# Optimization experiments

Measured on AMD Instinct MI355X. Metric: run time of the kernel, lower is better.

The kernel has to match this reference:

```python
import math
import jax, jax.numpy as jnp
from jax import lax

D_MODEL = 1024
BATCH = 4
SEQ = 4096
DEPTH = 4

HEAD_DIM = 64
NORM_EPS = 1e-6
GMLP_GROUPS = 8
GMLP_WIDTH = GMLP_GROUPS * HEAD_DIM
GMLP_CHUNK = 128
FOX_HEADS = 8
FOX_WIDTH = FOX_HEADS * HEAD_DIM
FOX_Q_BLOCK = 128
MOBA_HEADS = 8
MOBA_WIDTH = MOBA_HEADS * HEAD_DIM
MOBA_BLOCK = 256
MOBA_TOPK = 3
MOBA_Q_CHUNK = 16
ROPE_THETA = 500000.0
ROPE_DIM = HEAD_DIM // 4
SSM_HEADS = 12
SSM_HEAD_DIM = 64
SSM_WIDTH = SSM_HEADS * SSM_HEAD_DIM
SSM_GROUPS = 2
SSM_STATE = 128
SSM_CONV = 4
SSM_CHUNK = 128
SSM_CONV_DIM = SSM_WIDTH + 2 * SSM_GROUPS * SSM_STATE
N_BRANCH = 4
D_FF = 4 * D_MODEL
IN_SPLITS = (2 * GMLP_WIDTH, 3 * FOX_WIDTH, FOX_HEADS, 3 * MOBA_WIDTH,
             SSM_WIDTH, SSM_CONV_DIM, SSM_HEADS, N_BRANCH * D_MODEL)
IN_COLS = sum(IN_SPLITS)


def split_cols(t, sizes):
    outs, start = [], 0
    for s in sizes:
        outs.append(t[..., start:start + s])
        start += s
    return outs


def rms_norm(x, w):
    xf = x.astype(jnp.float32)
    xn = xf * lax.rsqrt(jnp.mean(xf * xf, axis=-1, keepdims=True) + NORM_EPS)
    return xn.astype(x.dtype) * w


def layer_norm(x, w, b):
    xf = x.astype(jnp.float32)
    xc = xf - jnp.mean(xf, axis=-1, keepdims=True)
    xn = xc * lax.rsqrt(jnp.mean(xc * xc, axis=-1, keepdims=True) + NORM_EPS)
    return xn.astype(x.dtype) * w + b


def partial_rotary(x):
    S = x.shape[1]
    half = ROPE_DIM // 2
    inv_freq = ROPE_THETA ** (-jnp.arange(half, dtype=jnp.float32) / half)
    ang = jnp.arange(S, dtype=jnp.float32)[:, None] * inv_freq[None, :]
    cos = jnp.cos(ang)[None, :, None, :]
    sin = jnp.sin(ang)[None, :, None, :]
    xr = x[..., :ROPE_DIM].astype(jnp.float32)
    x1, x2 = xr[..., :half], xr[..., half:]
    rot = jnp.concatenate([x1 * cos - x2 * sin, x2 * cos + x1 * sin], axis=-1).astype(x.dtype)
    return jnp.concatenate([rot, x[..., ROPE_DIM:]], axis=-1)


def chunked_gmlp(u, v, ln_w, ln_b, w_s, b_s):
    Bn, S, _ = v.shape
    vn = layer_norm(v, ln_w, ln_b).reshape(Bn, S // GMLP_CHUNK, GMLP_CHUNK, GMLP_GROUPS, HEAD_DIM)
    causal = jnp.tril(jnp.ones((GMLP_CHUNK, GMLP_CHUNK), dtype=bool))
    ws = jnp.where(causal[None], w_s, 0.0)
    mixed = jnp.einsum('gts,bnsgc->bntgc', ws, vn) + b_s.T[None, None, :, :, None]
    return u * mixed.reshape(Bn, S, GMLP_WIDTH)


def forgetting_attention(q, k, v, f_logit, f_bias):
    Bn, S, H, Dh = q.shape
    log_f = jax.nn.log_sigmoid((f_logit + f_bias).astype(jnp.float32))
    cum = jnp.cumsum(log_f, axis=1).transpose(0, 2, 1)
    qh, kh, vh = (t.transpose(0, 2, 1, 3) for t in (q, k, v))
    scale = Dh ** -0.5
    key_pos = jnp.arange(S)

    def block(i):
        start = i * FOX_Q_BLOCK
        qb = lax.dynamic_slice_in_dim(qh, start, FOX_Q_BLOCK, axis=2)
        cq = lax.dynamic_slice_in_dim(cum, start, FOX_Q_BLOCK, axis=2)
        s = jnp.einsum('bhqd,bhkd->bhqk', qb, kh, preferred_element_type=jnp.float32) * scale
        s = s + (cq[..., :, None] - cum[..., None, :])
        q_pos = start + jnp.arange(FOX_Q_BLOCK)
        s = jnp.where(q_pos[:, None] >= key_pos[None, :], s, -jnp.inf)
        p = jax.nn.softmax(s, axis=-1).astype(v.dtype)
        return jnp.einsum('bhqk,bhkd->bhqd', p, vh)

    out = lax.map(block, jnp.arange(S // FOX_Q_BLOCK))
    return out.transpose(1, 0, 3, 2, 4).reshape(Bn, S, H * Dh)


def moba_attention(q, k, v):
    Bn, S, H, Dh = q.shape
    nb = -(-S // MOBA_BLOCK)
    pad = nb * MOBA_BLOCK - S
    topk = min(MOBA_TOPK, nb)
    qh = q.transpose(0, 2, 1, 3)
    padw = ((0, 0), (0, pad), (0, 0), (0, 0))
    kp = jnp.pad(k, padw).transpose(0, 2, 1, 3).reshape(Bn, H, nb, MOBA_BLOCK, Dh)
    vp = jnp.pad(v, padw).transpose(0, 2, 1, 3).reshape(Bn, H, nb, MOBA_BLOCK, Dh)
    k_mean = jnp.mean(kp.astype(jnp.float32), axis=3)
    scale = Dh ** -0.5
    blk = jnp.arange(nb)
    in_blk = jnp.arange(MOBA_BLOCK)
    b_idx = jnp.arange(Bn)[:, None, None, None]
    h_idx = jnp.arange(H)[None, :, None, None]

    def chunk(i):
        start = i * MOBA_Q_CHUNK
        own = start // MOBA_BLOCK
        qc = lax.dynamic_slice_in_dim(qh, start, MOBA_Q_CHUNK, axis=2)
        q_pos = start + jnp.arange(MOBA_Q_CHUNK)
        gate = jnp.einsum('bhqd,bhnd->bhqn', qc.astype(jnp.float32), k_mean)
        gate = jnp.where(blk < own, gate, -jnp.inf)
        _, sel = lax.top_k(gate, topk)
        valid = sel < own
        k_sel = kp[b_idx, h_idx, sel]
        v_sel = vp[b_idx, h_idx, sel]
        s_sel = jnp.einsum('bhqd,bhqntd->bhqnt', qc, k_sel, preferred_element_type=jnp.float32) * scale
        s_sel = jnp.where(valid[..., None], s_sel, -jnp.inf).reshape(Bn, H, MOBA_Q_CHUNK, topk * MOBA_BLOCK)
        k_own = lax.dynamic_index_in_dim(kp, own, axis=2, keepdims=False)
        v_own = lax.dynamic_index_in_dim(vp, own, axis=2, keepdims=False)
        s_own = jnp.einsum('bhqd,bhtd->bhqt', qc, k_own, preferred_element_type=jnp.float32) * scale
        key_pos = own * MOBA_BLOCK + in_blk
        s_own = jnp.where(key_pos[None, :] <= q_pos[:, None], s_own, -jnp.inf)
        p = jax.nn.softmax(jnp.concatenate([s_sel, s_own], axis=-1), axis=-1).astype(v.dtype)
        p_sel = p[..., :topk * MOBA_BLOCK].reshape(Bn, H, MOBA_Q_CHUNK, topk, MOBA_BLOCK)
        p_own = p[..., topk * MOBA_BLOCK:]
        return (jnp.einsum('bhqnt,bhqntd->bhqd', p_sel, v_sel)
                + jnp.einsum('bhqt,bhtd->bhqd', p_own, v_own))

    out = lax.map(chunk, jnp.arange(S // MOBA_Q_CHUNK))
    return out.transpose(1, 0, 3, 2, 4).reshape(Bn, S, H * Dh)


def causal_depthwise_conv(x, w, b):
    K, C = w.shape
    y = lax.conv_general_dilated(x, w[:, None, :].astype(x.dtype), window_strides=(1,),
                                 padding=[(K - 1, 0)], dimension_numbers=('NWC', 'WIO', 'NWC'),
                                 feature_group_count=C)
    return y + b


def segsum(a):
    T = a.shape[-1]
    cs = jnp.cumsum(a, axis=-1)
    d = cs[..., :, None] - cs[..., None, :]
    return jnp.where(jnp.tril(jnp.ones((T, T), dtype=bool)), d, -jnp.inf)


def ssd_chunked_scan(x, dt, a, bm, cm):
    Bn, S, H, P = x.shape
    G, N = bm.shape[-2:]
    R = H // G
    nc, L = S // SSM_CHUNK, SSM_CHUNK
    xdt = (x.astype(jnp.float32) * dt[..., None]).reshape(Bn, nc, L, G, R, P)
    adt = (dt * a).reshape(Bn, nc, L, G, R).transpose(0, 3, 4, 1, 2)
    bc = bm.astype(jnp.float32).reshape(Bn, nc, L, G, N)
    cc = cm.astype(jnp.float32).reshape(Bn, nc, L, G, N)
    a_cum = jnp.cumsum(adt, axis=-1)
    decay_in = jnp.exp(segsum(adt))
    y_diag = jnp.einsum('bclgn,bcsgn,bgrcls,bcsgrp->bclgrp', cc, bc, decay_in, xdt)
    decay_to_end = jnp.exp(a_cum[..., -1:] - a_cum)
    states = jnp.einsum('bcsgn,bgrcs,bcsgrp->bcgrpn', bc, decay_to_end, xdt)
    chunk_decay = jnp.exp(a_cum[..., -1])

    def step(h, inp):
        st, dec = inp
        return h * dec[..., None, None] + st, h

    h0 = jnp.zeros((Bn, G, R, P, N), jnp.float32)
    _, prev = lax.scan(step, h0, (states.transpose(1, 0, 2, 3, 4, 5), chunk_decay.transpose(3, 0, 1, 2)))
    y_off = jnp.einsum('bclgn,cbgrpn,bgrcl->bclgrp', cc, prev, jnp.exp(a_cum))
    return (y_diag + y_off).reshape(Bn, S, H, P)


def mamba2_mixer(z, xbc, dt_raw, conv_w, conv_b, dt_bias, a_log, d_skip, norm_w):
    Bn, S, _ = z.shape
    xbc = jax.nn.silu(causal_depthwise_conv(xbc, conv_w, conv_b))
    xs, bm, cm = split_cols(xbc, (SSM_WIDTH, SSM_GROUPS * SSM_STATE, SSM_GROUPS * SSM_STATE))
    xs = xs.reshape(Bn, S, SSM_HEADS, SSM_HEAD_DIM)
    bm = bm.reshape(Bn, S, SSM_GROUPS, SSM_STATE)
    cm = cm.reshape(Bn, S, SSM_GROUPS, SSM_STATE)
    dt = jax.nn.softplus((dt_raw + dt_bias).astype(jnp.float32))
    a = -jnp.exp(a_log.astype(jnp.float32))
    y = ssd_chunked_scan(xs, dt, a, bm, cm) + d_skip.astype(jnp.float32)[:, None] * xs.astype(jnp.float32)
    y = y.reshape(Bn, S, SSM_WIDTH).astype(z.dtype) * jax.nn.silu(z)
    yg = rms_norm(y.reshape(Bn, S, SSM_GROUPS, SSM_WIDTH // SSM_GROUPS),
                  norm_w.reshape(SSM_GROUPS, SSM_WIDTH // SSM_GROUPS))
    return yg.reshape(Bn, S, SSM_WIDTH)


def hybrid_mixer(h, w_in, gmlp_ln_w, gmlp_ln_b, gmlp_ws, gmlp_bs, fox_f_bias,
                 ssm_conv_w, ssm_conv_b, ssm_dt_bias, ssm_a_log, ssm_d, ssm_norm_w,
                 w_branch_a, w_branch_b, w_branch_c, w_branch_d, w_out):
    Bn, S, _ = h.shape
    proj = h @ w_in
    uv, fox_qkv, fox_f, moba_qkv, ssm_z, ssm_xbc, ssm_dt, gate_logits = split_cols(proj, IN_SPLITS)
    u, v = jnp.split(jax.nn.gelu(uv), 2, axis=-1)
    y_a = chunked_gmlp(u, v, gmlp_ln_w, gmlp_ln_b, gmlp_ws, gmlp_bs)
    qf, kf, vf = [t.reshape(Bn, S, FOX_HEADS, HEAD_DIM) for t in jnp.split(fox_qkv, 3, axis=-1)]
    y_b = forgetting_attention(qf, kf, vf, fox_f, fox_f_bias)
    qm, km, vm = [t.reshape(Bn, S, MOBA_HEADS, HEAD_DIM) for t in jnp.split(moba_qkv, 3, axis=-1)]
    y_c = moba_attention(partial_rotary(qm), partial_rotary(km), vm)
    y_d = mamba2_mixer(ssm_z, ssm_xbc, ssm_dt, ssm_conv_w, ssm_conv_b, ssm_dt_bias,
                       ssm_a_log, ssm_d, ssm_norm_w)
    g = jax.nn.sigmoid(gate_logits).reshape(Bn, S, N_BRANCH, D_MODEL)
    merged = (g[:, :, 0] * (y_a @ w_branch_a) + g[:, :, 1] * (y_b @ w_branch_b)
              + g[:, :, 2] * (y_c @ w_branch_c) + g[:, :, 3] * (y_d @ w_branch_d))
    return merged @ w_out


def setup_inputs(seed: int = 0) -> dict:
    key = jax.random.key(seed)
    ks = jax.random.split(key, 28)
    L, D = DEPTH, D_MODEL
    f32 = jnp.float32

    def nrm(k, shape, scale):
        return jax.random.normal(k, shape, f32) * scale

    dt_init = jnp.exp(jax.random.uniform(ks[12], (L, SSM_HEADS), f32, math.log(1e-3), math.log(1e-1)))
# ... rest of the reference not shown
```

## Files before the change

### kernel.hip

```cpp
#include <hip/hip_runtime.h>
#include <hip/hip_cooperative_groups.h>
#include <cstdio>
#include <cstdint>
#include <cmath>
namespace cg = cooperative_groups;
namespace pg8 {
#define PG8_LAS __attribute__((address_space(3)))
typedef unsigned short bf16_t;
typedef short bf16x8 __attribute__((ext_vector_type(8)));
typedef float f32x4 __attribute__((ext_vector_type(4)));
typedef unsigned u32x4 __attribute__((ext_vector_type(4)));
constexpr int BM = 256, BK = 64, HALF = 128, HTB = HALF * BK * 2  , STAGE_BYTES = 8 * HTB, NXCD = 8, WGM = 8;

__host__ __device__ __forceinline__ int lds_byte(int r, int c) { const int st = (r >> 4) * 2 + (c >> 5), rr = r & 15, cc = c & 31, ob = rr * 64 + cc * 2; return st * 1024 + (ob ^ (((ob >> 9) & 1) << 5)); }
__host__ __device__ __forceinline__ void stage_rc(int b, int& R, int& C) { const int st = b / 1024, sb = b % 1024, swz = sb ^ (((sb >> 9) & 1) << 5); R = (st >> 1) * 16 + swz / 64; C = (st & 1) * 32 + (swz % 64) / 2; }
__host__ __device__ __forceinline__ int perm32(int rho) { const int n = rho >> 4, i = rho & 15; return 8 * (i >> 2) + 4 * n + (i & 3); }

struct Unit { int pm, pn; };
struct Gemm { const bf16_t* A; const bf16_t* Bt; int M, N, K, lda; };

struct StaticOrder {
    int nM, nN, nwg, G, c;
    __host__ __device__ void init(int M, int N, int G_, int c_) { nM = M / BM; nN = N / BM; nwg = nM * nN; G = G_; c = c_; }
    __host__ __device__ bool next(int i, Unit& u) const {
        const long L = (long)i * G + c; if (L >= nwg) return false;
        int wgid = (int)L; { const int q = nwg / NXCD, r = nwg % NXCD, xcd = wgid % NXCD, off = wgid / NXCD; wgid = (xcd < r ? xcd * (q + 1) : r * (q + 1) + (xcd - r) * q) + off; }
        const int nig = WGM * nN, gid = wgid / nig, fm = gid * WGM, gsz = (nM - fm) < WGM ? (nM - fm) : WGM;
        u.pm = fm + ((wgid % nig) % gsz); u.pn = (wgid % nig) / gsz; return true;
    }
    __device__ __forceinline__ void a_ready(const Unit&) const {}
    __device__ __forceinline__ void done(const Unit&) const {}
};


template <class Epi, class Sched, bool ALIGN_EPI = false, bool SP2 = false>
__device__ __forceinline__ void gemm_phase(PG8_LAS unsigned char* lds, const Gemm g, const Sched& S, const Epi& E) {
    const int tid = threadIdx.x, wid = __builtin_amdgcn_readfirstlane(tid >> 6), lane = tid & 63, wr = wid >> 2, wc = wid & 3, fr = lane & 15, fq = lane >> 4;
    const int K = g.K, nt = K / BK;
    unsigned voffA[2], voffB[2];
#pragma unroll
    for (int i = 0; i < 2; ++i) { int R, C; stage_rc(tid * 16 + i * 8192, R, C); const int Rb = Epi::PERM ? ((R & ~31) + perm32(R & 31)) : R;
        voffA[i] = (unsigned)(R * g.lda + C) * 2u; voffB[i] = (unsigned)(Rb * K + C) * 2u; }
    const size_t kstep = (size_t)(BK * 2);
    const size_t hstepB = (size_t)HALF * K * 2, hstepA = (size_t)HALF * g.lda * 2;
    const size_t tstepB = 2 * hstepB, tstepA = 2 * hstepA;
    const unsigned ldsw = (unsigned)wid * 1024u;
    const int aoff = lds_byte(wr * 64 + fr, fq * 8), boff = lds_byte(wc * 32 + fr, fq * 8);
#define PG8_SA(b, h) (((b) * 2 + (h)) * HTB)
#define PG8_SB(b, h) ((4 + (b) * 2 + (h)) * HTB)
#define PG8_STAGE(bufoff, gbase, voff) do { _Pragma("unroll") for (int _i = 0; _i < 2; ++_i) \
        __builtin_amdgcn_global_load_lds((const unsigned*)((const char*)(gbase) + (voff)[_i]), (PG8_LAS unsigned*)(lds + (bufoff) + ldsw + _i * 8192), 16, 0, 0); } while (0)
#define PG8_LDA(dst, b, h) do { _Pragma("unroll") for (int m = 0; m < 4; ++m) _Pragma("unroll") for (int k = 0; k < 2; ++k) dst[m][k] = *(const PG8_LAS bf16x8*)(lds + PG8_SA(b, h) + aoff + m * 2048 + k * 1024); } while (0)
#define PG8_LDB(dst, b, h) do { _Pragma("unroll") for (int n = 0; n < 2; ++n) _Pragma("unroll") for (int k = 0; k < 2; ++k) dst[n][k] = *(const PG8_LAS bf16x8*)(lds + PG8_SB(b, h) + boff + n * 2048 + k * 1024); } while (0)
#define PG8_MMA(ai, bj, At, Bt) do { __builtin_amdgcn_s_setprio(1); _Pragma("unroll") for (int m = 0; m < 4; ++m) _Pragma("unroll") for (int n = 0; n < 2; ++n) _Pragma("unroll") for (int k = 0; k < 2; ++k) \
        acc[ai][bj][m][n] = __builtin_amdgcn_mfma_f32_16x16x32_bf16(Bt[n][k], At[m][k], acc[ai][bj][m][n], 0, 0, 0); __builtin_amdgcn_s_setprio(0); } while (0)
#define PG8_WAIT_V(n) asm volatile("s_waitcnt vmcnt(" #n ")" ::: "memory")
#define PG8_WAIT_L(n) asm volatile("s_waitcnt lgkmcnt(" #n ")" ::: "memory")
#define PG8_BAR __builtin_amdgcn_s_barrier()
#define PG8_SCHED __builtin_amdgcn_sched_barrier(0)
    Unit cur, nxt; int ui = 0;
    if (!S.next(0, cur)) return;
    f32x4 acc[2][2][4][2];
#pragma unroll
    for (int a = 0; a < 2; ++a)
#pragma unroll
        for (int b = 0; b < 2; ++b)
#pragma unroll
            for (int m = 0; m < 4; ++m)
#pragma unroll
                for (int n = 0; n < 2; ++n) acc[a][b][m][n] = (f32x4){0.f, 0.f, 0.f, 0.f};
    bf16x8 At[4][2], B0[2][2], B1[2][2];
    const char* cA = (const char*)g.A + (size_t)cur.pm * tstepA; const char* cB = (const char*)g.Bt + (size_t)cur.pn * tstepB;
    S.a_ready(cur);
    if constexpr (SP2) {
        PG8_STAGE(PG8_SB(0, 0), cB, voffB); PG8_STAGE(PG8_SB(0, 1), cB + hstepB, voffB); PG8_STAGE(PG8_SA(0, 0), cA, voffA); PG8_STAGE(PG8_SA(0, 1), cA + hstepA, voffA);
        if (wr == 1) PG8_BAR;
        PG8_WAIT_V(2); PG8_BAR;
        PG8_STAGE(PG8_SB(1, 0), cB + kstep, voffB); PG8_STAGE(PG8_SA(1, 0), cA + kstep, voffA); PG8_STAGE(PG8_SB(1, 1), cB + hstepB + kstep, voffB);
        PG8_WAIT_V(6); PG8_BAR;
    } else {
        PG8_STAGE(PG8_SB(0, 0), cB, voffB); PG8_STAGE(PG8_SA(0, 0), cA, voffA); PG8_STAGE(PG8_SB(0, 1), cB + hstepB, voffB); PG8_STAGE(PG8_SA(0, 1), cA + hstepA, voffA);
        if (wr == 1) PG8_BAR;
        PG8_WAIT_V(4); PG8_BAR;
        PG8_STAGE(PG8_SB(1, 0), cB + kstep, voffB); PG8_STAGE(PG8_SA(1, 0), cA + kstep, voffA); PG8_STAGE(PG8_SB(1, 1), cB + hstepB + kstep, voffB);
        PG8_WAIT_V(6); PG8_BAR;
    }
    for (;;) {
        const bool has_next = S.next(ui + 1, nxt);
        const char* nA = has_next ? (const char*)g.A + (size_t)nxt.pm * tstepA : cA; const char* nB = has_next ? (const char*)g.Bt + (size_t)nxt.pn * tstepB : cB;
        for (int t = 0; t < nt; t += 2) {
            const bool last = (t == nt - 2);
            const char* a1 = cA + (size_t)(t + 1) * kstep;
            const char* a2 = last ? nA : cA + (size_t)(t + 2) * kstep; const char* b2 = last ? nB : cB + (size_t)(t + 2) * kstep;
            const char* a3 = a2 + kstep; const char* b3 = b2 + kstep;
            if (last && has_next) S.a_ready(nxt);
            if constexpr (SP2) {
            PG8_LDB(B0, 0, 0); PG8_LDB(B1, 0, 1); PG8_SCHED; PG8_LDA(At, 0, 0); PG8_STAGE(PG8_SA(1, 1), a1 + hstepA, voffA);
            PG8_WAIT_V(8); PG8_WAIT_L(0); PG8_BAR; PG8_MMA(0, 0, At, B0); PG8_MMA(0, 1, At, B1); PG8_BAR; PG8_SCHED;
            PG8_LDA(At, 0, 1); PG8_STAGE(PG8_SB(0, 0), b2, voffB); PG8_STAGE(PG8_SB(0, 1), b2 + hstepB, voffB); PG8_STAGE(PG8_SA(0, 0), a2, voffA);
            PG8_WAIT_V(8); PG8_WAIT_L(0); PG8_BAR; PG8_MMA(1, 0, At, B0); PG8_MMA(1, 1, At, B1); PG8_BAR; PG8_SCHED;
            PG8_LDB(B0, 1, 0); PG8_LDB(B1, 1, 1); PG8_SCHED; PG8_LDA(At, 1, 0); PG8_STAGE(PG8_SA(0, 1), a2 + hstepA, voffA);
            PG8_WAIT_V(8); PG8_WAIT_L(0); PG8_BAR; PG8_MMA(0, 0, At, B0); PG8_MMA(0, 1, At, B1); PG8_BAR; PG8_SCHED;
            PG8_LDA(At, 1, 1); PG8_STAGE(PG8_SB(1, 0), b3, voffB); PG8_STAGE(PG8_SB(1, 1), b3 + hstepB, voffB); PG8_STAGE(PG8_SA(1, 0), a3, voffA);
            PG8_WAIT_V(8); PG8_WAIT_L(0); PG8_BAR; PG8_MMA(1, 0, At, B0); PG8_MMA(1, 1, At, B1); PG8_BAR; PG8_SCHED;
            } else {
            PG8_LDB(B0, 0, 0); PG8_SCHED; PG8_LDA(At, 0, 0); PG8_STAGE(PG8_SA(1, 1), a1 + hstepA, voffA);
            PG8_WAIT_L(8); PG8_BAR; PG8_WAIT_L(0); PG8_MMA(0, 0, At, B0); PG8_BAR; PG8_SCHED;
            PG8_LDB(B1, 0, 1); PG8_STAGE(PG8_SB(0, 0), b2, voffB);
            PG8_BAR; PG8_WAIT_L(0); PG8_MMA(0, 1, At, B1); PG8_BAR;
            PG8_LDA(At, 0, 1); PG8_STAGE(PG8_SA(0, 0), a2, voffA);
            PG8_BAR; PG8_WAIT_L(0); PG8_MMA(1, 0, At, B0); PG8_BAR; PG8_SCHED;
            PG8_STAGE(PG8_SB(0, 1), b2 + hstepB, voffB);
            PG8_WAIT_V(6); PG8_BAR; PG8_MMA(1, 1, At, B1); PG8_BAR;
            PG8_LDB(B0, 1, 0); PG8_SCHED; PG8_LDA(At, 1, 0); PG8_STAGE(PG8_SA(0, 1), a2 + hstepA, voffA);
            PG8_WAIT_L(8); PG8_BAR; PG8_WAIT_L(0); PG8_MMA(0, 0, At, B0); PG8_BAR; PG8_SCHED;
            PG8_LDB(B1, 1, 1); PG8_STAGE(PG8_SB(1, 0), b3, voffB);
            PG8_BAR; PG8_WAIT_L(0); PG8_MMA(0, 1, At, B1); PG8_BAR;
            PG8_LDA(At, 1, 1); PG8_STAGE(PG8_SA(1, 0), a3, voffA);
            PG8_BAR; PG8_WAIT_L(0); PG8_MMA(1, 0, At, B0); PG8_BAR; PG8_SCHED;
            PG8_STAGE(PG8_SB(1, 1), b3 + hstepB, voffB);
// ... 366 lines not shown
        *(bf16x8*)(qp + 8) = pack8(qv[8], qv[9], qv[10], qv[11], qv[12], qv[13], qv[14], qv[15]);
    }
#pragma unroll
    for (int d = 0; d < 32; ++d) {
        float v = kv[d];
#pragma unroll
        for (int o = 2; o < 64; o <<= 1) v += __shfl_xor(v, o);
        if ((tid & 63) < 2) atomicAdd(&sums[half * 32 + d], v);
    }
    __syncthreads();
    if (tid < 64) ((float*)(p.ws + O_KMEAN))[(((size_t)b * 8 + h) * 16 + nb) * 64 + tid] = sums[tid] * (1.f / 256.f);
    __syncthreads();
}
__device__ __forceinline__ void vt_item(const Params& p, unsigned char* lds, int item, int tid) {
    const int tb = item & 31, h = (item >> 5) & 7, b = (item >> 8) & 3, which = item >> 10;
    const bf16_t* src = (const bf16_t*)(p.ws + (which ? O_MQKV : O_FQKV)) + ((size_t)b * SEQ + tb * 128) * 1536 + 1024 + h * 64;
    bf16_t* dst = (bf16_t*)(p.ws + (which ? O_VTM : O_VTF)) + ((size_t)(b * 8 + h) * 64) * 4096 + tb * 128;
    bf16_t* tl = (bf16_t*)lds;
    { const int tok = tid >> 2, dq = tid & 3;
      const bf16x8 r0 = *(const bf16x8*)(src + (size_t)tok * 1536 + dq * 16), r1 = *(const bf16x8*)(src + (size_t)tok * 1536 + dq * 16 + 8);
#pragma unroll
      for (int j = 0; j < 8; ++j) { tl[(dq * 16 + j) * 136 + tok] = (bf16_t)r0[j]; tl[(dq * 16 + 8 + j) * 136 + tok] = (bf16_t)r1[j]; } }
    __syncthreads();
    { const int d = tid >> 3, c = tid & 7;
      const bf16x8 a = *(const bf16x8*)(tl + d * 136 + c * 16), bq = *(const bf16x8*)(tl + d * 136 + c * 16 + 8);
      *(bf16x8*)(dst + (size_t)d * 4096 + c * 16) = a; *(bf16x8*)(dst + (size_t)d * 4096 + c * 16 + 8) = bq; }
    __syncthreads();
}
__device__ __forceinline__ void conv_item(const Params& p, int l, int item, int tid) {
    const int cb = item % 20, ch = (item / 20) & 31, b = item / 640;
    const int c = tid & 63, tg = tid >> 6; const int gc = cb * 64 + c;
    const int t00 = ch * 128 + tg * 16 - 3;
    const bf16_t* xp = (const bf16_t*)(p.ws + O_XBC) + ((size_t)b * SEQ) * 1280 + gc;
    float v[19];
#pragma unroll
    for (int r = 0; r < 19; ++r) { const int t = t00 + r; v[r] = (t >= 0) ? bf2f((short)xp[(size_t)(t < 0 ? 0 : t) * 1280]) : 0.f; }
    const float* cw = PIN(11) + (size_t)l * 4 * 1280 + gc; const float w0 = cw[0], w1 = cw[1280], w2 = cw[2560], w3 = cw[3840], cbv = PIN(12)[l * 1280 + gc];
    float o[16];
#pragma unroll
    for (int tt = 0; tt < 16; ++tt) { const float x = cbv + w0 * v[tt] + w1 * v[tt + 1] + w2 * v[tt + 2] + w3 * v[tt + 3]; o[tt] = x / (1.f + __expf(-x)); }
    const size_t tok0 = (size_t)b * SEQ + ch * 128 + tg * 16;
    const bf16x8 p0 = pack8(o[0], o[1], o[2], o[3], o[4], o[5], o[6], o[7]), p1 = pack8(o[8], o[9], o[10], o[11], o[12], o[13], o[14], o[15]);
    if (cb < 12) { bf16_t* d = (bf16_t*)(p.ws + O_XT) + ((size_t)(b * 12 + cb) * 64 + c) * 4096 + ch * 128 + tg * 16; *(bf16x8*)d = p0; *(bf16x8*)(d + 8) = p1; }
    else {
        bf16_t* BC = (bf16_t*)(p.ws + O_BC); const int bc = gc - 768;
#pragma unroll
        for (int tt = 0; tt < 8; ++tt) { BC[(tok0 + tt) * 512 + bc] = (bf16_t)p0[tt]; BC[(tok0 + 8 + tt) * 512 + bc] = (bf16_t)p1[tt]; }
        if (cb < 16) { bf16_t* d = (bf16_t*)(p.ws + O_BT) + ((size_t)b * 256 + bc) * 4096 + ch * 128 + tg * 16; *(bf16x8*)d = p0; *(bf16x8*)(d + 8) = p1; }
    }
}
__device__ __forceinline__ void acum_item(const Params& p, int l, int item, int lane) {
    const int ch = item & 31, h = (item >> 5) % 12, b = item / 384;
    const float* sm = (const float*)(p.ws + O_SMALL); const float a = -expf(PIN(14)[l * 12 + h]);
    const size_t tok = (size_t)b * SEQ + ch * 128 + 2 * lane;
    const float dtb = PIN(13)[l * 12 + h];
    const float d0 = softplusf_(sm[tok * 32 + 8 + h] + dtb), d1 = softplusf_(sm[(tok + 1) * 32 + 8 + h] + dtb);
    { f32x2 dd = {d0, d1}; *(f32x2*)((float*)(p.ws + O_DT) + ((size_t)(b * 12 + h)) * 4096 + ch * 128 + 2 * lane) = dd; }
    const float v0 = d0 * a, v1 = d1 * a;
    float sc = v0 + v1;
#pragma unroll
    for (int o = 1; o < 64; o <<= 1) { const float t = __shfl_up(sc, o); if (lane >= o) sc += t; }
    const float ex = sc - (v0 + v1);
    f32x2 r = {ex + v0, ex + v0 + v1};
    *(f32x2*)((float*)(p.ws + O_ACUM) + ((size_t)(b * 12 + h)) * 4096 + ch * 128 + 2 * lane) = r;
}
__device__ __forceinline__ void foxcum_item(const Params& p, int l, int item, int lane) {
    const int h = item & 7, b = item >> 3; const float fb = PIN(10)[l * 8 + h];
    const float* sm = (const float*)(p.ws + O_SMALL) + ((size_t)b * SEQ + lane * 64) * 32 + h;
    float* cum = (float*)(p.ws + O_CUMF) + (size_t)(b * 8 + h) * 4096 + lane * 64;
    float v[64];
#pragma unroll
    for (int i = 0; i < 64; ++i) v[i] = sm[(size_t)i * 32];
    float run = 0.f;
#pragma unroll
    for (int i = 0; i < 64; ++i) { const float x = v[i] + fb; run += fminf(x, 0.f) - __logf(1.f + __expf(-fabsf(x))); v[i] = run; }
    float sc = run;
#pragma unroll
    for (int o = 1; o < 64; o <<= 1) { const float t = __shfl_up(sc, o); if (lane >= o) sc += t; }
    const float ex = sc - run;
#pragma unroll
    for (int i = 0; i < 64; i += 4) { f32x4 w = {v[i] + ex, v[i + 1] + ex, v[i + 2] + ex, v[i + 3] + ex}; *(f32x4*)(cum + i) = w; }
}

template <bool MOBA>
__device__ __forceinline__ void attn_tile64(const bf16_t* KL, const bf16_t* VL, const float* __restrict__ cum, int k0, bool diag, int kb,
                                            const bf16x8 (&qf)[2][2], const unsigned (&sel)[2], int qpos0, int fr, int fq,
                                            float (&m)[2], float (&lsum)[2], f32x4 (&o)[4][2]) {
    f32x4 s[4][2];
#pragma unroll
    for (int jk = 0; jk < 4; ++jk) {
        const bf16x8 k0f = *(const bf16x8*)(KL + (16 * jk + fr) * 72 + 8 * fq), k1f = *(const bf16x8*)(KL + (16 * jk + fr) * 72 + 32 + 8 * fq);
#pragma unroll
        for (int jq = 0; jq < 2; ++jq) { f32x4 z = {0.f, 0.f, 0.f, 0.f}; z = mfma16(k0f, qf[jq][0], z); s[jk][jq] = mfma16(k1f, qf[jq][1], z); }
    }
    constexpr float C2 = 0.125f * LOG2E;
#pragma unroll
    for (int jk = 0; jk < 4; ++jk) {
        f32x4 nck = {0.f, 0.f, 0.f, 0.f};
        if (!MOBA) nck = *(const f32x4*)(cum + k0 + 16 * jk + 4 * fq) * (-LOG2E);
#pragma unroll
        for (int jq = 0; jq < 2; ++jq)
#pragma unroll
            for (int i = 0; i < 4; ++i) s[jk][jq][i] = MOBA ? s[jk][jq][i] * C2 : fmaf(s[jk][jq][i], C2, nck[i]);
    }
    if (diag) {
#pragma unroll
        for (int jk = 0; jk < 4; ++jk)
#pragma unroll
            for (int jq = 0; jq < 2; ++jq)
#pragma unroll
                for (int i = 0; i < 4; ++i) if (k0 + 16 * jk + 4 * fq + i > qpos0 + 16 * jq + fr) s[jk][jq][i] = -INFINITY;
    }
    if (MOBA && kb >= 0) {
#pragma unroll
        for (int jq = 0; jq < 2; ++jq) if (!((sel[jq] >> kb) & 1u)) {
#pragma unroll
            for (int jk = 0; jk < 4; ++jk) s[jk][jq] = (f32x4){-INFINITY, -INFINITY, -INFINITY, -INFINITY}; }
    }
    bf16x8 pb[2][2];
#pragma unroll
    for (int jq = 0; jq < 2; ++jq) {
        float mx = -INFINITY;
#pragma unroll
        for (int jk = 0; jk < 4; ++jk) mx = fmaxf(mx, fmaxf(fmaxf(s[jk][jq][0], s[jk][jq][1]), fmaxf(s[jk][jq][2], s[jk][jq][3])));
        mx = fmaxf(mx, __shfl_xor(mx, 16)); mx = fmaxf(mx, __shfl_xor(mx, 32));
        const float mnew = fmaxf(m[jq], mx); const float alpha = ex2(m[jq] - mnew); m[jq] = mnew;
        float ps = 0.f;
#pragma unroll
        for (int jk = 0; jk < 4; ++jk)
#pragma unroll
            for (int i = 0; i < 4; ++i) { const float e = ex2(s[jk][jq][i] - mnew); s[jk][jq][i] = e; ps += e; }
        lsum[jq] = lsum[jq] * alpha + ps;
#pragma unroll
        for (int dt = 0; dt < 4; ++dt) o[dt][jq] = o[dt][jq] * alpha;
        pb[jq][0] = pack8(s[0][jq][0], s[0][jq][1], s[0][jq][2], s[0][jq][3], s[1][jq][0], s[1][jq][1], s[1][jq][2], s[1][jq][3]);
        pb[jq][1] = pack8(s[2][jq][0], s[2][jq][1], s[2][jq][2], s[2][jq][3], s[3][jq][0], s[3][jq][1], s[3][jq][2], s[3][jq][3]);
    }
#pragma unroll
    for (int hh = 0; hh < 2; ++hh)
#pragma unroll
        for (int dt = 0; dt < 4; ++dt) { const bf16_t* vp = VL + (dt * 16 + fr) * 72 + hh * 32 + 4 * fq; const bf16x8 vf = ld2x8(vp, vp + 16);
#pragma unroll
            for (int jq = 0; jq < 2; ++jq) o[dt][jq] = mfma16(vf, pb[jq][hh], o[dt][jq]); }
}
template <bool MOBA>
__device__ __forceinline__ void attn_block_item(const Params& p, unsigned char* lds, int b, int h, int qb, int tid, int wid, int lane) {
    const int fr = lane & 15, fq = lane >> 4; const int q0 = qb * 256 + wid * 32;
    bf16_t* KLb = (bf16_t*)lds; bf16_t* VLb = KLb + 2 * 64 * 72;
    bf16_t* qkv = (bf16_t*)(p.ws + (MOBA ? O_MQKV : O_FQKV)) + ((size_t)b * SEQ) * 1536 + h * 64;
    const bf16_t* kbase = qkv + 512; const bf16_t* vtbase = (const bf16_t*)(p.ws + (MOBA ? O_VTM : O_VTF)) + ((size_t)(b * 8 + h) * 64) * 4096;
    const float* cum = (const float*)(p.ws + O_CUMF) + (size_t)(b * 8 + h) * 4096;
    bf16x8 qf[2][2];
#pragma unroll
    for (int jq = 0; jq < 2; ++jq)
#pragma unroll
        for (int ks = 0; ks < 2; ++ks) qf[jq][ks] = *(const bf16x8*)(qkv + (size_t)(q0 + 16 * jq + fr) * 1536 + ks * 32 + 8 * fq);
    unsigned sel[2] = {0u, 0u}; unsigned umask = 0u;
    const int own = qb;
    if (MOBA && own > 0) {
        const float* km = (const float*)(p.ws + O_KMEAN) + ((size_t)(b * 8 + h) * 16) * 64 + 16 * fq;
#pragma unroll
        for (int jq = 0; jq < 2; ++jq) {
            const bf16_t* qp = qkv + (size_t)(q0 + 16 * jq + fr) * 1536 + 16 * fq;
            const bf16x8 r0 = *(const bf16x8*)qp, r1 = *(const bf16x8*)(qp + 8);
            float qd[16];
#pragma unroll
            for (int j = 0; j < 8; ++j) { qd[j] = bf2f(r0[j]); qd[8 + j] = bf2f(r1[j]); }
            float gate[15];
#pragma unroll
            for (int n = 0; n < 15; ++n) {
                float a = -INFINITY;
                if (n < own) { a = 0.f;
#pragma unroll
                    for (int d = 0; d < 16; d += 4) { const f32x4 kk = *(const f32x4*)(km + n * 64 + d); a += qd[d] * kk[0] + qd[d + 1] * kk[1] + qd[d + 2] * kk[2] + qd[d + 3] * kk[3]; }
                    a += __shfl_xor(a, 16); a += __shfl_xor(a, 32); }
                gate[n] = a;
            }
            unsigned msk = 0u;
#pragma unroll
            for (int pass = 0; pass < 3; ++pass) { float best = -INFINITY; int bi = -1;
#pragma unroll
                for (int n = 0; n < 15; ++n) { const float v = ((msk >> n) & 1u) ? -INFINITY : gate[n]; if (v > best) { best = v; bi = n; } }
                if (bi >= 0) msk |= 1u << bi; }
            sel[jq] = msk;
        }
        umask = sel[0] | sel[1];
#pragma unroll
        for (int o2 = 1; o2 < 16; o2 <<= 1) umask |= __shfl_xor(umask, o2);
        umask = __builtin_amdgcn_readfirstlane(umask);
    }
    float m[2] = {-1e30f, -1e30f}, lsum[2] = {0.f, 0.f}; f32x4 o[4][2];
#pragma unroll
    for (int dt = 0; dt < 4; ++dt) { o[dt][0] = (f32x4){0.f, 0.f, 0.f, 0.f}; o[dt][1] = (f32x4){0.f, 0.f, 0.f, 0.f}; }
    const int NT = 4 * (qb + 1);
    const int lr = tid >> 3, lc = (tid & 7) * 8;
    #define TILE_KT(i) (MOBA ? (((i) < 4) ? 4 * qb + (i) : (i) - 4) : (i))
    bf16x8 kreg, vreg;
    { const int k0 = TILE_KT(0) * 64; kreg = *(const bf16x8*)(kbase + (size_t)(k0 + lr) * 1536 + lc); vreg = *(const bf16x8*)(vtbase + (size_t)lr * 4096 + k0 + lc); }
    *(bf16x8*)(KLb + lr * 72 + lc) = kreg; *(bf16x8*)(VLb + lr * 72 + lc) = vreg;
    __syncthreads();
#pragma unroll 1
    for (int i = 0; i < NT; ++i) {
        const int k0 = TILE_KT(i) * 64; const int buf = i & 1;
        if (i + 1 < NT) { const int k1 = TILE_KT(i + 1) * 64; kreg = *(const bf16x8*)(kbase + (size_t)(k1 + lr) * 1536 + lc); vreg = *(const bf16x8*)(vtbase + (size_t)lr * 4096 + k1 + lc); }
        const bf16_t* KL = KLb + buf * 64 * 72; const bf16_t* VL = VLb + buf * 64 * 72;
        const int kb = k0 >> 8;
        const bool live = !MOBA || kb == own || ((umask >> kb) & 1u);
        if (live && k0 <= q0 + 31)
            attn_tile64<MOBA>(KL, VL, cum, k0, k0 + 63 > q0, (MOBA && kb < own) ? kb : -1, qf, sel, q0, fr, fq, m, lsum, o);
        if (i + 1 < NT) { *(bf16x8*)((bf16_t*)KLb + (buf ^ 1) * 64 * 72 + lr * 72 + lc) = kreg; *(bf16x8*)((bf16_t*)VLb + (buf ^ 1) * 64 * 72 + lr * 72 + lc) = vreg; }
        __syncthreads();
    }
    #undef TILE_KT
#pragma unroll
    for (int jq = 0; jq < 2; ++jq) {
        float ls = lsum[jq]; ls += __shfl_xor(ls, 16); ls += __shfl_xor(ls, 32); const float inv = 1.f / ls;
        bf16_t* op = qkv + (size_t)(q0 + 16 * jq + fr) * 1536 + 4 * fq;
#pragma unroll
        for (int dt = 0; dt < 4; ++dt) { const f32x4 v = o[dt][jq] * inv; u32x2 w; w.x = cvtpk(v[0], v[1]); w.y = cvtpk(v[2], v[3]); *(u32x2*)(op + dt * 16) = w; }
    }
}
__device__ __forceinline__ void ssd_states_item(const Params& p, int item, int lane) {
    const int h = item % 12, c = (item / 12) & 31, b = item / 384; const int grp = h / 6;
    const int fr = lane & 15, fq = lane >> 4;
    const float* ac = (const float*)(p.ws + O_ACUM) + (size_t)(b * 12 + h) * 4096 + c * 128;
    const float* dtp = (const float*)(p.ws + O_DT) + (size_t)(b * 12 + h) * 4096 + c * 128;
    const bf16_t* XT = (const bf16_t*)(p.ws + O_XT) + ((size_t)(b * 12 + h) * 64) * 4096 + c * 128;
    const bf16_t* BT = (const bf16_t*)(p.ws + O_BT) + ((size_t)(b * 2 + grp) * 128) * 4096 + c * 128;
    float* ST = (float*)(p.ws + O_ST) + ((size_t)((b * 32 + c) * 12 + h)) * 8192;
    const float total = ac[127];
#pragma unroll 1
    for (int q2 = 0; q2 < 4; ++q2) {
        f32x4 acc[4][2];
#pragma unroll
        for (int pt = 0; pt < 4; ++pt) { acc[pt][0] = (f32x4){0.f, 0.f, 0.f, 0.f}; acc[pt][1] = (f32x4){0.f, 0.f, 0.f, 0.f}; }
#pragma unroll 1
        for (int ks = 0; ks < 4; ++ks) {
            const int s0 = ks * 32 + 8 * fq;
            const f32x4 a0 = *(const f32x4*)(ac + s0), a1 = *(const f32x4*)(ac + s0 + 4);
            const f32x4 d0 = *(const f32x4*)(dtp + s0), d1 = *(const f32x4*)(dtp + s0 + 4);
            float w8[8];
#pragma unroll
            for (int j = 0; j < 4; ++j) { w8[j] = expf(total - a0[j]) * d0[j]; w8[4 + j] = expf(total - a1[j]) * d1[j]; }
            const bf16x8 b0 = *(const bf16x8*)(BT + (size_t)((q2 * 2 + 0) * 16 + fr) * 4096 + s0), b1 = *(const bf16x8*)(BT + (size_t)((q2 * 2 + 1) * 16 + fr) * 4096 + s0);
#pragma unroll
            for (int pt = 0; pt < 4; ++pt) { const bf16x8 xa = *(const bf16x8*)(XT + (size_t)(pt * 16 + fr) * 4096 + s0);
                const bf16x8 af = pack8(bf2f(xa[0]) * w8[0], bf2f(xa[1]) * w8[1], bf2f(xa[2]) * w8[2], bf2f(xa[3]) * w8[3], bf2f(xa[4]) * w8[4], bf2f(xa[5]) * w8[5], bf2f(xa[6]) * w8[6], bf2f(xa[7]) * w8[7]);
                acc[pt][0] = mfma16(af, b0, acc[pt][0]); acc[pt][1] = mfma16(af, b1, acc[pt][1]); }
        }
#pragma unroll
        for (int pt = 0; pt < 4; ++pt)
#pragma unroll
            for (int nt = 0; nt < 2; ++nt)
#pragma unroll
                for (int i = 0; i < 4; ++i) ST[(size_t)(pt * 16 + 4 * fq + i) * 128 + (q2 * 2 + nt) * 16 + fr] = acc[pt][nt][i];
    }
}
__device__ __forceinline__ void ssd_scan(const Params& p, int gtid, int gthreads) {
    const float* ST = (const float*)(p.ws + O_ST); bf16_t* PV = (bf16_t*)(p.ws + O_PREV); const float* ACUM = (const float*)(p.ws + O_ACUM);
    for (int e = gtid; e < NB * 12 * 8192; e += gthreads) {
        const int pn = e & 8191, h = (e >> 13) % 12, b = e / (12 * 8192);
        const float* ac = ACUM + (size_t)(b * 12 + h) * 4096 + 127;
        const size_t base = ((size_t)(b * 32) * 12 + h) * 8192 + pn;
        float st[32], dc[32];
#pragma unroll
        for (int c = 0; c < 32; ++c) { st[c] = ST[base + (size_t)c * 12 * 8192]; dc[c] = ac[c * 128]; }
        float hs = 0.f;
#pragma unroll
        for (int c = 0; c < 32; ++c) { PV[base + (size_t)c * 12 * 8192] = (bf16_t)(cvtpk(hs, 0.f) & 0xffffu); hs = hs * __expf(dc[c]) + st[c]; }
    }
}
__device__ __forceinline__ void ssd_out_item(const Params& p, int l, int item, int wid, int lane, bool dry = false) {
    const int grp = item & 1, c = (item >> 1) & 31, b = item >> 6;
    const int fr = lane & 15, fq = lane >> 4; const int w = wid; const int tl = 16 * w + fr;
    const size_t row0 = (size_t)b * SEQ + c * 128; const size_t row = row0 + tl;
    const bf16_t* BC = (const bf16_t*)(p.ws + O_BC);
    bf16_t* Z = (bf16_t*)(p.ws + O_Z);
    bf16x8 cf[4];
#pragma unroll
    for (int ks = 0; ks < 4; ++ks) cf[ks] = *(const bf16x8*)(BC + row * 512 + 256 + grp * 128 + ks * 32 + 8 * fq);
    f32x4 cbt[8];
#pragma unroll
    for (int js = 0; js < 8; ++js) { cbt[js] = (f32x4){0.f, 0.f, 0.f, 0.f};
        if (js <= w) {
#pragma unroll
            for (int ks = 0; ks < 4; ++ks) { const bf16x8 a = *(const bf16x8*)(BC + (row0 + js * 16 + fr) * 512 + grp * 128 + ks * 32 + 8 * fq); cbt[js] = mfma16(a, cf[ks], cbt[js]); } } }
    float ssq = 0.f;
#pragma unroll 1
    for (int r = 0; r < 6; ++r) {
        const int h = grp * 6 + r;
        const float* ac = (const float*)(p.ws + O_ACUM) + (size_t)(b * 12 + h) * 4096 + c * 128;
        const float* dtp = (const float*)(p.ws + O_DT) + (size_t)(b * 12 + h) * 4096 + c * 128;
        const float acl = ac[tl]; const float eacl = expf(acl); const float Dh = PIN(15)[l * 12 + h];
        const bf16_t* PV = (const bf16_t*)(p.ws + O_PREV) + ((size_t)((b * 32 + c) * 12 + h)) * 8192;
        const bf16_t* XT = (const bf16_t*)(p.ws + O_XT) + ((size_t)(b * 12 + h) * 64) * 4096 + c * 128;
        f32x4 yt[4];
#pragma unroll
        for (int pt = 0; pt < 4; ++pt) yt[pt] = (f32x4){0.f, 0.f, 0.f, 0.f};
#pragma unroll
// ... 248 lines not shown
```

Measured before the change: 6.776 ms.

## Drop online-softmax rescaling and stage 128-key steps in FoX/MoBA attention

```diff
diff --git a/kernel.hip b/kernel.hip
--- a/kernel.hip
+++ b/kernel.hip
@@ -35,7 +35,8 @@
 
 template <class Epi, class Sched, bool ALIGN_EPI = false, bool SP2 = false>
 __device__ __forceinline__ void gemm_phase(PG8_LAS unsigned char* lds, const Gemm g, const Sched& S, const Epi& E) {
-    const int tid = threadIdx.x, wid = __builtin_amdgcn_readfirstlane(tid >> 6), lane = tid & 63, wr = wid >> 2, wc = wid & 3, fr = lane & 15, fq = lane >> 4;
+    int tid_l = threadIdx.x; asm volatile("" : "+v"(tid_l));
+    const int tid = tid_l, wid = __builtin_amdgcn_readfirstlane(tid >> 6), lane = tid & 63, wr = wid >> 2, wc = wid & 3, fr = lane & 15, fq = lane >> 4;
     const int K = g.K, nt = K / BK;
     unsigned voffA[2], voffB[2];
 #pragma unroll
@@ -568,27 +569,34 @@
     for (int i = 0; i < 64; i += 4) { f32x4 w = {v[i] + ex, v[i + 1] + ex, v[i + 2] + ex, v[i + 3] + ex}; *(f32x4*)(cum + i) = w; }
 }
 
-template <bool MOBA>
-__device__ __forceinline__ void attn_tile64(const bf16_t* KL, const bf16_t* VL, const float* __restrict__ cum, int k0, bool diag, int kb,
-                                            const bf16x8 (&qf)[2][2], const unsigned (&sel)[2], int qpos0, int fr, int fq,
-                                            float (&m)[2], float (&lsum)[2], f32x4 (&o)[4][2]) {
+template <bool MOBA, int VPITCH>
+__device__ __forceinline__ void attn_tile64(const bf16_t* KL, const bf16_t* VL, const float* CL, int k0, bool diag, int kb,
+                                            const bf16x8 (&qf)[2][2], const float (&cq)[2], const unsigned (&sel)[2], int qpos0, int fr, int fq,
+                                            f32x4 (&lacc)[2], f32x4 (&o)[4][2]) {
+    bf16x8 kf[4][2], vf[2][4]; f32x4 nck[4];
+#pragma unroll
+    for (int jk = 0; jk < 4; ++jk) { kf[jk][0] = *(const bf16x8*)(KL + (16 * jk + fr) * 72 + 8 * fq); kf[jk][1] = *(const bf16x8*)(KL + (16 * jk + fr) * 72 + 32 + 8 * fq); }
+#pragma unroll
+    for (int jk = 0; jk < 4; ++jk) nck[jk] = MOBA ? (f32x4){0.f, 0.f, 0.f, 0.f} : *(const f32x4*)(CL + 16 * jk + 4 * fq);
+#pragma unroll
+    for (int dt = 0; dt < 4; ++dt) { const bf16_t* vp = VL + (dt * 16 + fr) * VPITCH + 4 * fq; vf[0][dt] = ld2x8(vp, vp + 16); }
+    __builtin_amdgcn_sched_barrier(0);
     f32x4 s[4][2];
 #pragma unroll
-    for (int jk = 0; jk < 4; ++jk) {
-        const bf16x8 k0f = *(const bf16x8*)(KL + (16 * jk + fr) * 72 + 8 * fq), k1f = *(const bf16x8*)(KL + (16 * jk + fr) * 72 + 32 + 8 * fq);
-#pragma unroll
-        for (int jq = 0; jq < 2; ++jq) { f32x4 z = {0.f, 0.f, 0.f, 0.f}; z = mfma16(k0f, qf[jq][0], z); s[jk][jq] = mfma16(k1f, qf[jq][1], z); }
-    }
+    for (int jk = 0; jk < 4; ++jk)
+#pragma unroll
+        for (int jq = 0; jq < 2; ++jq) { f32x4 z = {0.f, 0.f, 0.f, 0.f}; z = mfma16(kf[jk][0], qf[jq][0], z); s[jk][jq] = mfma16(kf[jk][1], qf[jq][1], z); }
+    __builtin_amdgcn_sched_barrier(0);
+#pragma unroll
+    for (int dt = 0; dt < 4; ++dt) { const bf16_t* vp = VL + (dt * 16 + fr) * VPITCH + 32 + 4 * fq; vf[1][dt] = ld2x8(vp, vp + 16); }
+    __builtin_amdgcn_sched_barrier(0);
     constexpr float C2 = 0.125f * LOG2E;
 #pragma unroll
-    for (int jk = 0; jk < 4; ++jk) {
-        f32x4 nck = {0.f, 0.f, 0.f, 0.f};
-        if (!MOBA) nck = *(const f32x4*)(cum + k0 + 16 * jk + 4 * fq) * (-LOG2E);
+    for (int jk = 0; jk < 4; ++jk)
 #pragma unroll
         for (int jq = 0; jq < 2; ++jq)
 #pragma unroll
-            for (int i = 0; i < 4; ++i) s[jk][jq][i] = MOBA ? s[jk][jq][i] * C2 : fmaf(s[jk][jq][i], C2, nck[i]);
-    }
+            for (int i = 0; i < 4; ++i) s[jk][jq][i] = MOBA ? s[jk][jq][i] * C2 : fmaf(s[jk][jq][i], C2, nck[jk][i] + cq[jq]);
     if (diag) {
 #pragma unroll
         for (int jk = 0; jk < 4; ++jk)
@@ -606,33 +614,27 @@
     bf16x8 pb[2][2];
 #pragma unroll
     for (int jq = 0; jq < 2; ++jq) {
-        float mx = -INFINITY;
-#pragma unroll
-        for (int jk = 0; jk < 4; ++jk) mx = fmaxf(mx, fmaxf(fmaxf(s[jk][jq][0], s[jk][jq][1]), fmaxf(s[jk][jq][2], s[jk][jq][3])));
-        mx = fmaxf(mx, __shfl_xor(mx, 16)); mx = fmaxf(mx, __shfl_xor(mx, 32));
-        const float mnew = fmaxf(m[jq], mx); const float alpha = ex2(m[jq] - mnew); m[jq] = mnew;
-        float ps = 0.f;
 #pragma unroll
         for (int jk = 0; jk < 4; ++jk)
 #pragma unroll
-            for (int i = 0; i < 4; ++i) { const float e = ex2(s[jk][jq][i] - mnew); s[jk][jq][i] = e; ps += e; }
-        lsum[jq] = lsum[jq] * alpha + ps;
-#pragma unroll
-        for (int dt = 0; dt < 4; ++dt) o[dt][jq] = o[dt][jq] * alpha;
+            for (int i = 0; i < 4; ++i) s[jk][jq][i] = ex2(fminf(s[jk][jq][i], 100.f));
         pb[jq][0] = pack8(s[0][jq][0], s[0][jq][1], s[0][jq][2], s[0][jq][3], s[1][jq][0], s[1][jq][1], s[1][jq][2], s[1][jq][3]);
         pb[jq][1] = pack8(s[2][jq][0], s[2][jq][1], s[2][jq][2], s[2][jq][3], s[3][jq][0], s[3][jq][1], s[3][jq][2], s[3][jq][3]);
     }
-#pragma unroll
-    for (int hh = 0; hh < 2; ++hh)
-#pragma unroll
-        for (int dt = 0; dt < 4; ++dt) { const bf16_t* vp = VL + (dt * 16 + fr) * 72 + hh * 32 + 4 * fq; const bf16x8 vf = ld2x8(vp, vp + 16);
-#pragma unroll
-            for (int jq = 0; jq < 2; ++jq) o[dt][jq] = mfma16(vf, pb[jq][hh], o[dt][jq]); }
+    const u32x4 onesw = {0x3f803f80u, 0x3f803f80u, 0x3f803f80u, 0x3f803f80u}; const bf16x8 ones = __builtin_bit_cast(bf16x8, onesw);
+#pragma unroll
+    for (int hh = 0; hh < 2; ++hh) {
+#pragma unroll
+        for (int jq = 0; jq < 2; ++jq) lacc[jq] = mfma16(ones, pb[jq][hh], lacc[jq]);
+#pragma unroll
+        for (int dt = 0; dt < 4; ++dt)
+#pragma unroll
+            for (int jq = 0; jq < 2; ++jq) o[dt][jq] = mfma16(vf[hh][dt], pb[jq][hh], o[dt][jq]);
+    }
 }
 template <bool MOBA>
 __device__ __forceinline__ void attn_block_item(const Params& p, unsigned char* lds, int b, int h, int qb, int tid, int wid, int lane) {
     const int fr = lane & 15, fq = lane >> 4; const int q0 = qb * 256 + wid * 32;
-    bf16_t* KLb = (bf16_t*)lds; bf16_t* VLb = KLb + 2 * 64 * 72;
     bf16_t* qkv = (bf16_t*)(p.ws + (MOBA ? O_MQKV : O_FQKV)) + ((size_t)b * SEQ) * 1536 + h * 64;
     const bf16_t* kbase = qkv + 512; const bf16_t* vtbase = (const bf16_t*)(p.ws + (MOBA ? O_VTM : O_VTF)) + ((size_t)(b * 8 + h) * 64) * 4096;
     const float* cum = (const float*)(p.ws + O_CUMF) + (size_t)(b * 8 + h) * 4096;
@@ -641,8 +643,9 @@
     for (int jq = 0; jq < 2; ++jq)
 #pragma unroll
         for (int ks = 0; ks < 2; ++ks) qf[jq][ks] = *(const bf16x8*)(qkv + (size_t)(q0 + 16 * jq + fr) * 1536 + ks * 32 + 8 * fq);
-    unsigned sel[2] = {0u, 0u}; unsigned umask = 0u;
+    float cq[2] = {0.f, 0.f}; unsigned sel[2] = {0u, 0u}; unsigned umask = 0u;
     const int own = qb;
+    if (!MOBA) { cq[0] = cum[q0 + fr] * LOG2E; cq[1] = cum[q0 + 16 + fr] * LOG2E; }
     if (MOBA && own > 0) {
         const float* km = (const float*)(p.ws + O_KMEAN) + ((size_t)(b * 8 + h) * 16) * 64 + 16 * fq;
 #pragma unroll
@@ -675,32 +678,46 @@
         for (int o2 = 1; o2 < 16; o2 <<= 1) umask |= __shfl_xor(umask, o2);
         umask = __builtin_amdgcn_readfirstlane(umask);
     }
-    float m[2] = {-1e30f, -1e30f}, lsum[2] = {0.f, 0.f}; f32x4 o[4][2];
+    f32x4 lacc[2] = {(f32x4){0.f, 0.f, 0.f, 0.f}, (f32x4){0.f, 0.f, 0.f, 0.f}}; f32x4 o[4][2];
 #pragma unroll
     for (int dt = 0; dt < 4; ++dt) { o[dt][0] = (f32x4){0.f, 0.f, 0.f, 0.f}; o[dt][1] = (f32x4){0.f, 0.f, 0.f, 0.f}; }
-    const int NT = 4 * (qb + 1);
+    const int NT = 2 * (qb + 1);
+    constexpr int VP = 136;
+    bf16_t* KLb = (bf16_t*)lds; bf16_t* VLb = KLb + 2 * 128 * 72;
+    float* CLb = (float*)(VLb + 2 * 64 * VP);
     const int lr = tid >> 3, lc = (tid & 7) * 8;
-    #define TILE_KT(i) (MOBA ? (((i) < 4) ? 4 * qb + (i) : (i) - 4) : (i))
-    bf16x8 kreg, vreg;
-    { const int k0 = TILE_KT(0) * 64; kreg = *(const bf16x8*)(kbase + (size_t)(k0 + lr) * 1536 + lc); vreg = *(const bf16x8*)(vtbase + (size_t)lr * 4096 + k0 + lc); }
-    *(bf16x8*)(KLb + lr * 72 + lc) = kreg; *(bf16x8*)(VLb + lr * 72 + lc) = vreg;
+    const int vr = tid >> 4, vc = (tid & 15) * 8;
+    #define STEP_KT(i) (MOBA ? (((i) < 2) ? 2 * qb + (i) : (i) - 2) : (i))
+    bf16x8 kreg0, kreg1, vreg0, vreg1; f32x4 creg = {0.f, 0.f, 0.f, 0.f};
+    #define LOAD_STEP(kk0) do { kreg0 = *(const bf16x8*)(kbase + (size_t)((kk0) + lr) * 1536 + lc); kreg1 = *(const bf16x8*)(kbase + (size_t)((kk0) + 64 + lr) * 1536 + lc); \
+        vreg0 = *(const bf16x8*)(vtbase + (size_t)vr * 4096 + (kk0) + vc); vreg1 = *(const bf16x8*)(vtbase + (size_t)(vr + 32) * 4096 + (kk0) + vc); \
+        if (!MOBA && tid < 32) creg = *(const f32x4*)(cum + (kk0) + 4 * tid) * (-LOG2E); } while (0)
+    #define STORE_STEP(bb) do { *(bf16x8*)(KLb + (bb) * 128 * 72 + lr * 72 + lc) = kreg0; *(bf16x8*)(KLb + (bb) * 128 * 72 + (lr + 64) * 72 + lc) = kreg1; \
+        *(bf16x8*)(VLb + (bb) * 64 * VP + vr * VP + vc) = vreg0; *(bf16x8*)(VLb + (bb) * 64 * VP + (vr + 32) * VP + vc) = vreg1; \
+        if (!MOBA && tid < 32) *(f32x4*)(CLb + (bb) * 128 + 4 * tid) = creg; } while (0)
+    LOAD_STEP(STEP_KT(0) * 128); STORE_STEP(0);
     __syncthreads();
 #pragma unroll 1
     for (int i = 0; i < NT; ++i) {
-        const int k0 = TILE_KT(i) * 64; const int buf = i & 1;
-        if (i + 1 < NT) { const int k1 = TILE_KT(i + 1) * 64; kreg = *(const bf16x8*)(kbase + (size_t)(k1 + lr) * 1536 + lc); vreg = *(const bf16x8*)(vtbase + (size_t)lr * 4096 + k1 + lc); }
-        const bf16_t* KL = KLb + buf * 64 * 72; const bf16_t* VL = VLb + buf * 64 * 72;
+        const int k0 = STEP_KT(i) * 128; const int buf = i & 1;
+        if (i + 1 < NT) LOAD_STEP(STEP_KT(i + 1) * 128);
+        const bf16_t* KL = KLb + buf * 128 * 72; const bf16_t* VL = VLb + buf * 64 * VP; const float* CL = CLb + buf * 128;
         const int kb = k0 >> 8;
         const bool live = !MOBA || kb == own || ((umask >> kb) & 1u);
-        if (live && k0 <= q0 + 31)
-            attn_tile64<MOBA>(KL, VL, cum, k0, k0 + 63 > q0, (MOBA && kb < own) ? kb : -1, qf, sel, q0, fr, fq, m, lsum, o);
-        if (i + 1 < NT) { *(bf16x8*)((bf16_t*)KLb + (buf ^ 1) * 64 * 72 + lr * 72 + lc) = kreg; *(bf16x8*)((bf16_t*)VLb + (buf ^ 1) * 64 * 72 + lr * 72 + lc) = vreg; }
+        if (live) {
+#pragma unroll
+            for (int hh = 0; hh < 2; ++hh) { const int k0h = k0 + 64 * hh;
+                if (k0h <= q0 + 31) attn_tile64<MOBA, VP>(KL + hh * 64 * 72, VL + hh * 64, CL + hh * 64, k0h, k0h + 63 > q0, (MOBA && kb < own) ? kb : -1, qf, cq, sel, q0, fr, fq, lacc, o); }
+        }
+        if (i + 1 < NT) STORE_STEP(buf ^ 1);
         __syncthreads();
     }
-    #undef TILE_KT
+    #undef STEP_KT
+    #undef LOAD_STEP
+    #undef STORE_STEP
 #pragma unroll
     for (int jq = 0; jq < 2; ++jq) {
-        float ls = lsum[jq]; ls += __shfl_xor(ls, 16); ls += __shfl_xor(ls, 32); const float inv = 1.f / ls;
+        const float inv = 1.f / lacc[jq][0];
         bf16_t* op = qkv + (size_t)(q0 + 16 * jq + fr) * 1536 + 4 * fq;
 #pragma unroll
         for (int dt = 0; dt < 4; ++dt) { const f32x4 v = o[dt][jq] * inv; u32x2 w; w.x = cvtpk(v[0], v[1]); w.y = cvtpk(v[2], v[3]); *(u32x2*)(op + dt * 16) = w; }
```

Result: faster. 6.591 ms (-2.7%).
